# Performance work log

Measured on AMD Instinct MI355X. Metric: run time of the kernel, lower is better.

## Reference

```python
import math
import jax, jax.numpy as jnp
from jax import lax

D_MODEL = 1024
BATCH = 32
SEQ = 256
DEPTH = 4
DEC_BATCH = 8
DEC_SEQ = 4096
PAST_LEN = 256

GRID_W = 64
HEAD_DIM = 64
GQA_HEADS = 8
GQA_KV_HEADS = 2
GQA_GROUP = GQA_HEADS // GQA_KV_HEADS
GQA_WIDTH = GQA_HEADS * HEAD_DIM
CONV_WIDTH = D_MODEL // 4
DIFF_HEADS = 4
DIFF_QK_DIM = 32
DIFF_V_DIM = 2 * DIFF_QK_DIM
DIFF_WIDTH = DIFF_HEADS * DIFF_V_DIM
MIX_WIDTH = GQA_WIDTH + CONV_WIDTH + DIFF_WIDTH
IN_SIZES = (GQA_WIDTH, GQA_KV_HEADS * HEAD_DIM, GQA_KV_HEADS * HEAD_DIM,
            CONV_WIDTH, CONV_WIDTH, CONV_WIDTH,
            DIFF_HEADS * 2 * DIFF_QK_DIM, DIFF_HEADS * 2 * DIFF_QK_DIM, DIFF_WIDTH)
IN_WIDTH = sum(IN_SIZES)
D_FF = 2816
CONV_W = 3
Q_BLOCK = 128
ROPE_THETA = 10000.0
NORM_EPS = 1e-6
N_MOD = 6


def rms_norm(x, g):
    xf = x.astype(jnp.float32)
    y = xf * lax.rsqrt(jnp.mean(xf * xf, axis=-1, keepdims=True) + NORM_EPS)
    return (y * g.astype(jnp.float32)).astype(x.dtype)


def split_cols(z, sizes):
    out, s = [], 0
    for n in sizes:
        out.append(z[..., s:s + n])
        s += n
    return out


def dwconv3(x, w, b):
    t = x.shape[1]
    xp = jnp.pad(x, ((0, 0), (1, 1), (0, 0)))
    return xp[:, :t] * w[0] + xp[:, 1:t + 1] * w[1] + xp[:, 2:] * w[2] + b


def axial_rope_tables(n_rows, dim):
    row = jnp.repeat(jnp.arange(n_rows), GRID_W).astype(jnp.float32)
    col = jnp.tile(jnp.arange(GRID_W), n_rows).astype(jnp.float32)
    nf = dim // 4
    freqs = ROPE_THETA ** (-jnp.arange(nf, dtype=jnp.float32) / nf)
    ar = row[:, None] * freqs[None, :]
    ac = col[:, None] * freqs[None, :]
    ang = jnp.concatenate([ar, ar, ac, ac], axis=-1)
    return jnp.cos(ang), jnp.sin(ang)


def apply_rope(x, cos, sin):
    d = x.shape[-1]
    xr = x.reshape(*x.shape[:-1], 2, 2, d // 4)
    rot = jnp.stack([-xr[..., 1, :], xr[..., 0, :]], axis=-2).reshape(x.shape)
    bshape = (1, x.shape[1]) + (1,) * (x.ndim - 3) + (d,)
    return (x * cos.reshape(bshape) + rot * sin.reshape(bshape)).astype(x.dtype)


def over_query_blocks(fn, q):
    b, t = q.shape[:2]
    nb = t // Q_BLOCK
    qb = jnp.moveaxis(q.reshape(b, nb, Q_BLOCK, *q.shape[2:]), 1, 0)
    out = lax.map(fn, qb)
    return jnp.moveaxis(out, 0, 1).reshape(b, t, *out.shape[3:])


def gqa_attend(q, k, v):
    b, t = q.shape[:2]
    q5 = q.reshape(b, t, GQA_KV_HEADS, GQA_GROUP, HEAD_DIM)
    scale = HEAD_DIM ** -0.5

    def blk(qb):
        s = jnp.einsum('bqkgd,bskd->bkgqs', qb, k).astype(jnp.float32) * scale
        p = jax.nn.softmax(s, axis=-1).astype(v.dtype)
        return jnp.einsum('bkgqs,bskd->bqkgd', p, v)

    return over_query_blocks(blk, q5).reshape(b, t, GQA_WIDTH)


def diff_attend(q, k, v, lam):
    scale = DIFF_QK_DIM ** -0.5

    def blk(qb):
        s = jnp.einsum('bqhcd,bshcd->bhcqs', qb, k).astype(jnp.float32) * scale
        p = jax.nn.softmax(s, axis=-1)
        a = (p[:, :, 0] - lam * p[:, :, 1]).astype(v.dtype)
        return jnp.einsum('bhqs,bshd->bqhd', a, v)

    return over_query_blocks(blk, q)


def trunk_layer(x, cond, lam_init, rope, ctx, w_mod, b_mod, norm1_g, w_in, gqa_qn_g, gqa_kn_g,
                conv_w, conv_b, diff_qn_g, diff_kn_g, diff_lambda, diff_subln_g, w_out,
                norm2_g, ffn_up, ffn_conv_w, ffn_conv_b, ffn_down):
    b, t = x.shape[:2]
    mods = (jax.nn.silu(cond) @ w_mod + b_mod).reshape(cond.shape[0], 1, N_MOD, D_MODEL)
    sh1, sc1, g1, sh2, sc2, g2 = [mods[:, :, i] for i in range(N_MOD)]

    h = rms_norm(x, norm1_g) * (1 + sc1) + sh1
    z = h @ w_in
    qg, kg, vg, cb, cc, cu, qd, kd, vd = split_cols(z, IN_SIZES)
    qg = rms_norm(qg.reshape(b, t, GQA_HEADS, HEAD_DIM), gqa_qn_g)
    kg = rms_norm(kg.reshape(b, t, GQA_KV_HEADS, HEAD_DIM), gqa_kn_g)
    vg = vg.reshape(b, t, GQA_KV_HEADS, HEAD_DIM)
    qd = rms_norm(qd.reshape(b, t, DIFF_HEADS, 2, DIFF_QK_DIM), diff_qn_g)
    kd = rms_norm(kd.reshape(b, t, DIFF_HEADS, 2, DIFF_QK_DIM), diff_kn_g)
    vd = vd.reshape(b, t, DIFF_HEADS, DIFF_V_DIM)
    own = (kg, vg, kd, vd)

    if rope is None:
        kg_all, vg_all, kd_all, vd_all = kg, vg, kd, vd
    else:
        cos64, sin64, cos32, sin32 = rope
        qg = apply_rope(qg, cos64, sin64)
        qd = apply_rope(qd, cos32, sin32)
        ck_g, cv_g, ck_d, cv_d = ctx
        kg_all = jnp.concatenate([apply_rope(kg, cos64, sin64), ck_g.astype(kg.dtype)], axis=1)
        vg_all = jnp.concatenate([vg, cv_g.astype(vg.dtype)], axis=1)
        kd_all = jnp.concatenate([apply_rope(kd, cos32, sin32), ck_d.astype(kd.dtype)], axis=1)
        vd_all = jnp.concatenate([vd, cv_d.astype(vd.dtype)], axis=1)

    o_g = gqa_attend(qg, kg_all, vg_all)
    o_c = cb * dwconv3(cc * cu, conv_w, conv_b)
    lf = diff_lambda.astype(jnp.float32)
    lam = jnp.exp(jnp.sum(lf[0] * lf[1])) - jnp.exp(jnp.sum(lf[2] * lf[3])) + lam_init
    o_d = diff_attend(qd, kd_all, vd_all, lam)
    o_d = (rms_norm(o_d, diff_subln_g) * (1.0 - lam_init)).reshape(b, t, DIFF_WIDTH)
    x = x + g1 * (jnp.concatenate([o_g, o_c, o_d], axis=-1) @ w_out)

    h = rms_norm(x, norm2_g) * (1 + sc2) + sh2
    a, u = jnp.split(h @ ffn_up, 2, axis=-1)
    f = jax.nn.silu(dwconv3(a, ffn_conv_w, ffn_conv_b)) * u
    x = x + g2 * (f @ ffn_down)
    return x, own


def setup_inputs(seed: int = 0) -> dict:
    key = jax.random.key(seed)
    ks = jax.random.split(key, 32)
    f32 = jnp.float32
    nrm = lambda k, shape, s: jax.random.normal(k, shape, f32) * s
    return {
        'x_prompt': nrm(ks[0], (BATCH, SEQ, D_MODEL), 1.0),
        'x_sample': nrm(ks[1], (DEC_BATCH, DEC_SEQ, D_MODEL), 1.0),
        'cache_gqa_k': nrm(ks[2], (DEC_BATCH, DEPTH, PAST_LEN, GQA_KV_HEADS, HEAD_DIM), 1.0),
        'cache_gqa_v': nrm(ks[3], (DEC_BATCH, DEPTH, PAST_LEN, GQA_KV_HEADS, HEAD_DIM), 1.0),
        'cache_diff_k': nrm(ks[4], (DEC_BATCH, DEPTH, PAST_LEN, DIFF_HEADS, 2, DIFF_QK_DIM), 1.0),
        'cache_diff_v': nrm(ks[5], (DEC_BATCH, DEPTH, PAST_LEN, DIFF_HEADS, DIFF_V_DIM), 1.0),
        'c': nrm(ks[6], (DEC_BATCH, D_MODEL), 1.0),
        'c_ctx': nrm(ks[7], (D_MODEL,), 1.0),
        'w_mod': nrm(ks[8], (DEPTH, D_MODEL, N_MOD * D_MODEL), 0.5 * D_MODEL ** -0.5),
        'b_mod': nrm(ks[9], (DEPTH, N_MOD * D_MODEL), 0.01),
        'norm1_g': 1.0 + nrm(ks[10], (DEPTH, D_MODEL), 0.02),
        'w_in': nrm(ks[11], (DEPTH, D_MODEL, IN_WIDTH), D_MODEL ** -0.5),
        'gqa_qn_g': 1.0 + nrm(ks[12], (DEPTH, HEAD_DIM), 0.02),
        'gqa_kn_g': 1.0 + nrm(ks[13], (DEPTH, HEAD_DIM), 0.02),
        'conv_w': nrm(ks[14], (DEPTH, CONV_W, CONV_WIDTH), CONV_W ** -0.5),
        'conv_b': nrm(ks[15], (DEPTH, CONV_WIDTH), 0.01),
        'diff_qn_g': 1.0 + nrm(ks[16], (DEPTH, DIFF_QK_DIM), 0.02),
        'diff_kn_g': 1.0 + nrm(ks[17], (DEPTH, DIFF_QK_DIM), 0.02),
        'diff_lambda': nrm(ks[18], (DEPTH, 4, DIFF_QK_DIM), 0.1),
        'diff_subln_g': 1.0 + nrm(ks[19], (DEPTH, DIFF_V_DIM), 0.02),
        'w_out': nrm(ks[20], (DEPTH, MIX_WIDTH, D_MODEL), MIX_WIDTH ** -0.5),
        'norm2_g': 1.0 + nrm(ks[21], (DEPTH, D_MODEL), 0.02),
        'ffn_up': nrm(ks[22], (DEPTH, D_MODEL, 2 * D_FF), D_MODEL ** -0.5),
        'ffn_conv_w': nrm(ks[23], (DEPTH, CONV_W, D_FF), CONV_W ** -0.5),
        'ffn_conv_b': nrm(ks[24], (DEPTH, D_FF), 0.01),
        'ffn_down': nrm(ks[25], (DEPTH, D_FF, D_MODEL), D_FF ** -0.5),
    }


def reference(x_prompt, x_sample, cache_gqa_k, cache_gqa_v, cache_diff_k, cache_diff_v, c, c_ctx,
              w_mod, b_mod, norm1_g, w_in, gqa_qn_g, gqa_kn_g, conv_w, conv_b, diff_qn_g,
              diff_kn_g, diff_lambda, diff_subln_g, w_out, norm2_g, ffn_up, ffn_conv_w,
              ffn_conv_b, ffn_down):
    def layer_weights(l):
        return (w_mod[l], b_mod[l], norm1_g[l], w_in[l], gqa_qn_g[l], gqa_kn_g[l], conv_w[l],
                conv_b[l], diff_qn_g[l], diff_kn_g[l], diff_lambda[l], diff_subln_g[l], w_out[l],
                norm2_g[l], ffn_up[l], ffn_conv_w[l], ffn_conv_b[l], ffn_down[l])

    xp = x_prompt
    cond_ctx = c_ctx[None, :]
    ks_g, vs_g, ks_d, vs_d = [], [], [], []
    for l in range(DEPTH):
        lam_init = 0.8 - 0.6 * math.exp(-0.3 * l)
        xp, (kg, vg, kd, vd) = trunk_layer(xp, cond_ctx, lam_init, None, None, *layer_weights(l))
        ks_g.append(kg)
        vs_g.append(vg)
        ks_d.append(kd)
        vs_d.append(vd)
    new_gqa_k = jnp.stack(ks_g, axis=1)
    new_gqa_v = jnp.stack(vs_g, axis=1)
    new_diff_k = jnp.stack(ks_d, axis=1)
    new_diff_v = jnp.stack(vs_d, axis=1)

    n_rows = x_sample.shape[1] // GRID_W
    cos64, sin64 = axial_rope_tables(n_rows, HEAD_DIM)
    cos32, sin32 = axial_rope_tables(n_rows, DIFF_QK_DIM)
    rope = (cos64, sin64, cos32, sin32)
    xs = x_sample
    for l in range(DEPTH):
        lam_init = 0.8 - 0.6 * math.exp(-0.3 * l)
        ctx = (cache_gqa_k[:, l], cache_gqa_v[:, l], cache_diff_k[:, l], cache_diff_v[:, l])
        xs, _ = trunk_layer(xs, c, lam_init, rope, ctx, *layer_weights(l))

    return (xp, xs, new_gqa_k, new_gqa_v, new_diff_k, new_diff_v)
```

## Files before the change

kernel.hip:

```cpp
#include <hip/hip_runtime.h>
#include <hip/hip_cooperative_groups.h>
#include <cstdio>
#include <cstdint>
#include <cmath>
namespace cg = cooperative_groups;

#define LAS __attribute__((address_space(3)))
#define GAS __attribute__((address_space(1)))
typedef unsigned short bf16_t;
typedef short bf16x8 __attribute__((ext_vector_type(8)));
typedef short s16x4 __attribute__((ext_vector_type(4)));
typedef float f32x4 __attribute__((ext_vector_type(4)));
typedef float f32x16 __attribute__((ext_vector_type(16)));
typedef unsigned u32x4 __attribute__((ext_vector_type(4)));
typedef unsigned u32x2 __attribute__((ext_vector_type(2)));
typedef float f32x2 __attribute__((ext_vector_type(2)));
typedef __bf16 bf16x2_t __attribute__((ext_vector_type(2)));

__device__ __forceinline__ unsigned cvtpk(float lo, float hi) { f32x2 v = {lo, hi}; bf16x2_t b = __builtin_convertvector(v, bf16x2_t); return __builtin_bit_cast(unsigned, b); }
__device__ __forceinline__ int opaque_tid() { int t = threadIdx.x; asm volatile("" : "+v"(t)); return t; }
__device__ __forceinline__ float bf2f(unsigned short u) { return __uint_as_float(((unsigned)u) << 16); }

constexpr int DM = 1024, DEPTH = 4, NCOND = 9;
constexpr int M_CTX = 8192, M_ALL = 40960, NTM = 160;
// ... 462 lines not shown
            asm volatile("" : "+v"(negm)); } \
        float ps0 = 0.f, ps1 = 0.f; \
        _Pragma("unroll") for (int r = 0; r < 16; ++r) { P0[r] = __builtin_amdgcn_exp2f(P0[r]); P1[r] = __builtin_amdgcn_exp2f(P1[r]); ps0 += P0[r]; ps1 += P1[r]; } \
        l += ps0 + ps1; \
        _Pragma("unroll") for (int s = 0; s < 2; ++s) { u32x4 a4, b4; \
            a4.x = cvtpk(P0[8 * s + 0], P0[8 * s + 1]); a4.y = cvtpk(P0[8 * s + 2], P0[8 * s + 3]); a4.z = cvtpk(P0[8 * s + 4], P0[8 * s + 5]); a4.w = cvtpk(P0[8 * s + 6], P0[8 * s + 7]); \
            b4.x = cvtpk(P1[8 * s + 0], P1[8 * s + 1]); b4.y = cvtpk(P1[8 * s + 2], P1[8 * s + 3]); b4.z = cvtpk(P1[8 * s + 4], P1[8 * s + 5]); b4.w = cvtpk(P1[8 * s + 6], P1[8 * s + 7]); \
            pkn[s] = __builtin_bit_cast(bf16x8, a4); pkn[2 + s] = __builtin_bit_cast(bf16x8, b4); } } while (0)
#define ATT_STEP(P0, P1, N0, N1, T) do { \
        const bool more = (T) + 1 < NT, more2 = (T) + 2 < NT; \
        if (more2 && kload) kreg = *(const GAS u32x4*)(kg + (size_t)ATT_TI((T) + 2) * 64 * KROWB); \
        if (more) vreg = *(const GAS u32x4*)(vg + (size_t)ATT_TI((T) + 1) * 64 * 128); \
        float fsc = 1.f; bool resc; bf16x8 pkn[4]; \
        if (!YORD) { ATT_MPART(N0, N1, T); __builtin_amdgcn_sched_barrier(0); ATT_VPART(P0, P1, N0, N1); } \
        else { ATT_VPART(P0, P1, N0, N1); __builtin_amdgcn_sched_barrier(0); ATT_MPART(N0, N1, T); \
            if (__builtin_expect(resc, 0)) { _Pragma("unroll") for (int r = 0; r < 16; ++r) { o[0][r] *= fsc; o[1][r] *= fsc; } } } \
        _Pragma("unroll") for (int s = 0; s < 4; ++s) pk[s] = pkn[s]; \
        if (more2 && kload) *(LAS u32x4*)(Kb + ((T) & 1) * KBUF + kdst) = kreg; \
        if (more) *(LAS u32x4*)(Vb + vs_next + vdst) = vreg; \
        __syncthreads(); \
        vs_prev = vs_cur; vs_cur = vs_next; vs_next = (vs_next == 2 * VBUF) ? 0 : vs_next + VBUF; } while (0)
    f32x16 n0, n1;
    for (int t = 0; t < NT; t += 2) {
        ATT_STEP(p0, p1, n0, n1, t);
        ATT_STEP(n0, n1, p0, p1, t + 1);
    }
    {
        LAS const char* vb_ = Vb + vs_prev + vfo;
#pragma unroll
        for (int s_ = 0; s_ < 4; ++s_) {
#pragma unroll
            for (int db_ = 0; db_ < 2; ++db_) {
                const s16x4 lo_ = vtr(vb_ + (16 * s_) * ATT_VS + db_ * 64), hi_ = vtr(vb_ + (16 * s_ + 8) * ATT_VS + db_ * 64);
                const bf16x8 vf_ = __builtin_shufflevector(lo_, hi_, 0, 1, 2, 3, 4, 5, 6, 7);
                o[db_] = __builtin_amdgcn_mfma_f32_32x32x16_bf16(vf_, pk[s_], o[db_], 0, 0, 0);
            }
        }
    }
    __syncthreads();
#undef ATT_STEP
#undef ATT_TI
#undef ATT_VPART
#undef ATT_MPART
    lsum = xhalf_sum(l);
}

__device__ __forceinline__ void store_ot(const f32x16 (&o)[2], bf16_t* dst  , int h) {
#pragma unroll
    for (int db = 0; db < 2; ++db)
#pragma unroll
        for (int g = 0; g < 4; ++g) { u32x2 w; w.x = cvtpk(o[db][4 * g], o[db][4 * g + 1]); w.y = cvtpk(o[db][4 * g + 2], o[db][4 * g + 3]); *(GAS u32x2*)(dst + 32 * db + 8 * g + 4 * h) = w; }
}

struct AttnArgs { const bf16_t *QG, *QD, *KG, *VG, *KD, *VD, *CB, *PB; bf16_t* MIX; const float* conv_w; const float* conv_b; const float* subln_g; float lam, lam_init; };

__device__ __forceinline__ void attn_gqa_unit(const AttnArgs& A, LAS char* lds, int lat, int seq, int qh, int qb) {
    const int tid_ = opaque_tid(); const int wave = __builtin_amdgcn_readfirstlane(tid_ >> 6), lane = tid_ & 63, r32 = lane & 31, h = lane >> 5;
    const long R = lat ? 8192L + (long)SLAT * seq : 256L * seq; const int S = lat ? SLAT : 256;
    const size_t grow0 = (lat ? 8192 + (size_t)4096 * seq : (size_t)256 * seq) + 256 * qb + 32 * wave;
    const int kvh = qh >> 2;
    f32x16 o[2]; float ls;
    int NT = S / 64; asm volatile("" : "+s"(NT)); const int tst = (int)((((blockIdx.x >> 3) & 31) * NT) >> 5);
    if (wave < 4) flash_pass<64, false>(A.QG + grow0 * 512 + 64 * qh, 512, A.KG + (R * 2 + (long)kvh * S) * 64, A.VG + (R * 2 + (long)kvh * S) * 64, NT, tst, lds, o, ls);
    else flash_pass<64, true>(A.QG + grow0 * 512 + 64 * qh, 512, A.KG + (R * 2 + (long)kvh * S) * 64, A.VG + (R * 2 + (long)kvh * S) * 64, NT, tst, lds, o, ls);
    const float inv = 1.f / ls;
#pragma unroll
    for (int r = 0; r < 16; ++r) { o[0][r] *= inv; o[1][r] *= inv; }
    store_ot(o, A.MIX + (grow0 + r32) * 1024 + 64 * qh, h);
}
__device__ __forceinline__ void attn_diff_unit(const AttnArgs& A, LAS char* lds, int lat, int seq, int hd, int qb) {
    const int tid_ = opaque_tid(); const int wave = __builtin_amdgcn_readfirstlane(tid_ >> 6), lane = tid_ & 63, r32 = lane & 31, h = lane >> 5;
    const long R = lat ? 8192L + (long)SLAT * seq : 256L * seq; const int S = lat ? SLAT : 256;
    const size_t grow0 = (lat ? 8192 + (size_t)4096 * seq : (size_t)256 * seq) + 256 * qb + 32 * wave;
    f32x16 o0[2], o1[2]; float l0, l1;
    const bf16_t* V = A.VD + (R * 4 + (long)hd * S) * 64;
    int NT = S / 64; asm volatile("" : "+s"(NT)); const int tst = (int)((((blockIdx.x >> 3) & 31) * NT) >> 5);
    if (wave < 4) { flash_pass<32, false>(A.QD + grow0 * 256 + 64 * hd, 256, A.KD + (R * 8 + (long)(hd * 2) * S) * 32, V, NT, tst, lds, o0, l0);
        flash_pass<32, false>(A.QD + grow0 * 256 + 64 * hd + 32, 256, A.KD + (R * 8 + (long)(hd * 2 + 1) * S) * 32, V, NT, tst, lds, o1, l1); }
    else { flash_pass<32, true>(A.QD + grow0 * 256 + 64 * hd, 256, A.KD + (R * 8 + (long)(hd * 2) * S) * 32, V, NT, tst, lds, o0, l0);
        flash_pass<32, true>(A.QD + grow0 * 256 + 64 * hd + 32, 256, A.KD + (R * 8 + (long)(hd * 2 + 1) * S) * 32, V, NT, tst, lds, o1, l1); }
    const float i0 = 1.f / l0, i1 = A.lam / l1;
    float ss = 0.f;
#pragma unroll
    for (int db = 0; db < 2; ++db)
#pragma unroll
        for (int r = 0; r < 16; ++r) { const float v = o0[db][r] * i0 - o1[db][r] * i1; o0[db][r] = v; ss += v * v; }
    ss = xhalf_sum(ss);
    const float rstd = rsqrtf(ss * (1.f / 64.f) + EPS) * (1.f - A.lam_init);
#pragma unroll
    for (int db = 0; db < 2; ++db)
#pragma unroll
        for (int g = 0; g < 4; ++g) { const f32x4 g4 = *(const GAS f32x4*)(A.subln_g + 32 * db + 8 * g + 4 * h);
#pragma unroll
            for (int e = 0; e < 4; ++e) o0[db][4 * g + e] *= rstd * g4[e]; }
    store_ot(o0, A.MIX + (grow0 + r32) * 1024 + 768 + 64 * hd, h);
}

__device__ __forceinline__ void attn_phase(const AttnArgs& A, LAS char* lds, int G) {
    for (int u = blockIdx.x; u < 1920; u += G) {
        if (u < 512) { const int b = u & 7, r = u >> 3; attn_diff_unit(A, lds, 1, b, r >> 4, r & 15); }
        else if (u < 1536) { const int v = u - 512, b = v & 7, r = v >> 3; attn_gqa_unit(A, lds, 1, b, r & 7, r >> 3); }
        else if (u < 1664) { const int w = u - 1536; attn_diff_unit(A, lds, 0, w >> 2, w & 3, 0); }
        else { const int w = u - 1664; attn_gqa_unit(A, lds, 0, w >> 3, w & 7, 0); }
    }
    const int tid_c = opaque_tid();
    for (int idx = blockIdx.x * 512 + tid_c; idx < M_ALL * 32; idx += G * 512) {
        const int row = idx >> 5, c8 = (idx & 31) * 8;
        int t, S; if (row < M_CTX) { t = row & 255; S = 256; } else { t = (row - M_CTX) & 4095; S = 4096; }
        const u32x4 z = {0, 0, 0, 0};
        const u32x4 pc = *(const GAS u32x4*)(A.PB + (size_t)row * 256 + c8);
        const u32x4 pp = t > 0 ? *(const GAS u32x4*)(A.PB + (size_t)(row - 1) * 256 + c8) : z;
        const u32x4 pn = t < S - 1 ? *(const GAS u32x4*)(A.PB + (size_t)(row + 1) * 256 + c8) : z;
        const u32x4 cb = *(const GAS u32x4*)(A.CB + (size_t)row * 256 + c8);
        float res[8];
#pragma unroll
        for (int j = 0; j < 8; ++j) {
            const int sh = (j & 1) * 16;
            const float a = __uint_as_float(((pp[j >> 1] >> sh) & 0xffffu) << 16), b = __uint_as_float(((pc[j >> 1] >> sh) & 0xffffu) << 16), c = __uint_as_float(((pn[j >> 1] >> sh) & 0xffffu) << 16);
            const float g = __uint_as_float(((cb[j >> 1] >> sh) & 0xffffu) << 16);
            const int cc = c8 + j;
            res[j] = g * (A.conv_w[cc] * a + A.conv_w[256 + cc] * b + A.conv_w[512 + cc] * c + A.conv_b[cc]);
        }
        u32x4 w; w.x = cvtpk(res[0], res[1]); w.y = cvtpk(res[2], res[3]); w.z = cvtpk(res[4], res[5]); w.w = cvtpk(res[6], res[7]);
        *(GAS u32x4*)(A.MIX + (size_t)row * 1024 + 512 + c8) = w;
    }
}

__device__ __forceinline__ int sigma_map(int type, int i) {
    if (type == 1) return 8 * ((i >> 2) & 3) + 4 * (i >> 4) + (i & 3);
    if (type == 2) return 16 * ((i >> 3) & 1) + 8 * (i >> 4) + (i & 7);
    return i;
}
__device__ __forceinline__ void in_group(int g, int& Lbase, int& type) {
    const int pn = g >> 3, bj = (g >> 2) & 1, wc = g & 3;
    if (pn < 2) { Lbase = 64 * (4 * pn + wc) + 32 * bj; type = 0; }
    else if (pn == 2) { Lbase = (wc < 2 ? 512 + 64 * wc : 640 + 64 * (wc - 2)) + 32 * bj; type = 0; }
    else if (pn == 3) { Lbase = 768 + 128 * bj + 32 * wc; type = 1; }
    else if (pn < 6) { Lbase = 1024 + 256 * bj + 128 * (pn - 4) + 32 * wc; type = 1; }
    else if (pn < 8) { Lbase = (pn == 6 ? 1536 : 1792) + 64 * wc + 32 * bj; type = 2; }
    else { Lbase = 2048 + 64 * wc + 32 * bj; type = 1; }
}
__device__ __forceinline__ void transpose_item(const float* W, int K, int N, bf16_t* WT, int k0, int nphys0, int Lbase, int type, LAS float* scr, int lane) {
#pragma unroll 8
    for (int i = 0; i < 32; ++i) { const int kk = 2 * i + (lane >> 5); scr[kk * 33 + (lane & 31)] = ((const GAS float*)W)[(size_t)(k0 + kk) * N + Lbase + (lane & 31)]; }
    asm volatile("s_waitcnt lgkmcnt(0)" ::: "memory");
    const int c = lane & 7;
#pragma unroll
    for (int j = 0; j < 4; ++j) { const int n = (lane >> 3) + 8 * j; const LAS float* s = scr + (8 * c) * 33 + sigma_map(type, n);
        u32x4 o; o.x = cvtpk(s[0 * 33], s[1 * 33]); o.y = cvtpk(s[2 * 33], s[3 * 33]); o.z = cvtpk(s[4 * 33], s[5 * 33]); o.w = cvtpk(s[6 * 33], s[7 * 33]);
        *(GAS u32x4*)(WT + (size_t)(nphys0 + n) * K + k0 + 8 * c) = o; }
    asm volatile("s_waitcnt lgkmcnt(0)" ::: "memory");
}

struct Params {
    const float *x_prompt, *x_sample, *cache_gk, *cache_gv, *cache_dk, *cache_dv, *c, *c_ctx;
    const float *w_mod, *b_mod, *norm1_g, *w_in, *gqa_qn_g, *gqa_kn_g, *conv_w, *conv_b, *diff_qn_g, *diff_kn_g, *diff_lambda, *diff_subln_g, *w_out, *norm2_g, *ffn_up, *ffn_conv_w, *ffn_conv_b, *ffn_down;
// ... 166 lines not shown
            const unsigned og = xb_add(&bar[XB_TOP], 1u);
            const unsigned tg = og / nx;
            if (og + 1u == (tg + 1u) * nx) xb_add(&bar[XB_TOPGEN], 1u);
            else XB_SPIN(xb_ld(&bar[XB_TOPGEN]) == tg, bar);
            __builtin_amdgcn_fence(__ATOMIC_ACQUIRE, "agent");
            xb_add(&bar[XB_XGEN(b.x)], 1u);
            asm volatile("s_waitcnt vmcnt(0)" ::: "memory");
        } else {
            XB_SPIN(xb_ld(&bar[XB_XGEN(b.x)]) == gen, bar);
            __builtin_amdgcn_fence(__ATOMIC_ACQUIRE, "agent");
            asm volatile("s_waitcnt vmcnt(0)" ::: "memory");
        }
    }
    __syncthreads();
}

__global__ void __launch_bounds__(512, 2) fwd_kernel(Params P) {
    extern __shared__ __attribute__((aligned(16))) unsigned char lds_raw[];
    LAS unsigned char* lds = (LAS unsigned char*)lds_raw;
    cg::grid_group grid = cg::this_grid();
    const int G = gridDim.x;
    volatile LAS unsigned* bst = (volatile LAS unsigned*)(lds + MISC_OFF);
    if (threadIdx.x < 2) bst[threadIdx.x] = 0u;
    __syncthreads();
    XcdBarrier bar = xcd_barrier_post((unsigned*)(P.ws + WS_CTL), bst);
    int ph = 0;
#define PHASE_BEGIN if (ph >= P.ph_lo && ph < P.ph_hi) { unsigned char* ws = P.ws; float* outp = P.out; asm volatile("" : "+s"(ws), "+s"(outp));
#define PHASE_END   if (ph + 1 < P.ph_hi) { if (ph == 0) grid.sync(); else xcd_barrier(bar); } } ++ph;
    PHASE_BEGIN
#ifndef SKIP_PRO
        prologue(P, lds, G);
#endif
    PHASE_END
    for (int l = 0; l < DEPTH; ++l) {
        PHASE_BEGIN
            const float* xin_ctx = l == 0 ? P.x_prompt : outp; const float* xin_lat = l == 0 ? P.x_sample : outp + (size_t)M_CTX * DM;
            norm_phase(xin_ctx, xin_lat, P.norm1_g + l * DM, (const float*)(ws + WS_MODS) + (size_t)l * NCOND * 6144, 0, (bf16_t*)(ws + WS_XN), G);
            cache_phase(P, l, G);
        PHASE_END
        PHASE_BEGIN {
            const float* MISC = (const float*)(ws + WS_MISC);
            pg8::Gemm g{(const bf16_t*)(ws + WS_XN), (const bf16_t*)(ws + WS_WIN) + (size_t)l * INW * 1024, M_ALL, INW, 1024}; pg8::StaticOrder S; S.init(M_ALL, INW, G, blockIdx.x);
            EpiIn E{l, P.gqa_qn_g + l * 64, P.gqa_kn_g + l * 64, P.diff_qn_g + l * 32, P.diff_kn_g + l * 32, MISC + MI_R64C, MISC + MI_R64S, MISC + MI_R32C, MISC + MI_R32S,
                    (bf16_t*)(ws + WS_QG), (bf16_t*)(ws + WS_QD), (bf16_t*)(ws + WS_KG), (bf16_t*)(ws + WS_VG), (bf16_t*)(ws + WS_KD), (bf16_t*)(ws + WS_VD), (bf16_t*)(ws + WS_CB), (bf16_t*)(ws + WS_PB), outp};
#ifndef SKIP_IN
            pg8::gemm_phase(lds, lds + XCH_OFF, g, S, E);
#endif
        } PHASE_END
        PHASE_BEGIN {
            const float* MISC = (const float*)(ws + WS_MISC);
            AttnArgs A{(const bf16_t*)(ws + WS_QG), (const bf16_t*)(ws + WS_QD), (const bf16_t*)(ws + WS_KG), (const bf16_t*)(ws + WS_VG), (const bf16_t*)(ws + WS_KD), (const bf16_t*)(ws + WS_VD),
                       (const bf16_t*)(ws + WS_CB), (const bf16_t*)(ws + WS_PB), (bf16_t*)(ws + WS_XN), P.conv_w + l * 768, P.conv_b + l * 256, P.diff_subln_g + l * 64, MISC[MI_LAM + l], P.lam_init[l]};
#ifndef SKIP_ATT
            attn_phase(A, (LAS char*)lds, G);
#endif
        } PHASE_END
        PHASE_BEGIN {
            const float* xin_ctx = l == 0 ? P.x_prompt : outp; const float* xin_lat = l == 0 ? P.x_sample : outp + (size_t)M_CTX * DM;
            pg8::Gemm g{(const bf16_t*)(ws + WS_XN), (const bf16_t*)(ws + WS_WOUT) + (size_t)l * 1024 * 1024, M_ALL, 1024, 1024}; pg8::StaticOrder S; S.init(M_ALL, 1024, G, blockIdx.x);
            EpiRes E{xin_ctx, xin_lat, outp, (const float*)(ws + WS_MODS) + (size_t)l * NCOND * 6144 + 2 * 1024};
#ifndef SKIP_RES
            pg8::gemm_phase(lds, lds + XCH_OFF, g, S, E);
#endif
        } PHASE_END
        PHASE_BEGIN
            norm_phase(outp, outp + (size_t)M_CTX * DM, P.norm2_g + l * DM, (const float*)(ws + WS_MODS) + (size_t)l * NCOND * 6144, 3, (bf16_t*)(ws + WS_XN), G);
        PHASE_END
        PHASE_BEGIN {
            float* EPb = (float*)(ws + WS_EDGE);
            pg8::Gemm g{(const bf16_t*)(ws + WS_XN), (const bf16_t*)(ws + WS_WUP) + (size_t)l * UPW * 1024, M_ALL, UPW, 1024}; pg8::StaticOrder S; S.init(M_ALL, UPW, G, blockIdx.x);
            EpiUp E{P.ffn_conv_w + (size_t)l * 3 * DFF, P.ffn_conv_b + (size_t)l * DFF, (bf16_t*)(ws + WS_U), EPb, EPb + EDGE_ELEMS, EPb + 2 * EDGE_ELEMS};
#ifndef SKIP_UP
            pg8::gemm_phase(lds, lds + XCH_OFF, g, S, E);
#endif
        } PHASE_END
        PHASE_BEGIN {
            float* EPb = (float*)(ws + WS_EDGE);
            fixup_phase(P.ffn_conv_w + (size_t)l * 3 * DFF, (bf16_t*)(ws + WS_U), EPb, EPb + EDGE_ELEMS, EPb + 2 * EDGE_ELEMS, G);
        } PHASE_END
        PHASE_BEGIN {
            pg8::Gemm g{(const bf16_t*)(ws + WS_U), (const bf16_t*)(ws + WS_WDN) + (size_t)l * 1024 * DFF, M_ALL, 1024, DFF}; pg8::StaticOrder S; S.init(M_ALL, 1024, G, blockIdx.x);
            EpiRes E{outp, outp + (size_t)M_CTX * DM, outp, (const float*)(ws + WS_MODS) + (size_t)l * NCOND * 6144 + 5 * 1024};
#ifndef SKIP_RES
            pg8::gemm_phase(lds, lds + XCH_OFF, g, S, E);
#endif
        } PHASE_END
    }
}

constexpr int N_PHASES = 1 + DEPTH * 8;
#ifndef N_LAUNCH_SPLIT
#define N_LAUNCH_SPLIT 0
#endif

extern "C" void kernel_launch(void* const* d_in, const int* in_sizes, int n_in, void* d_out, int out_size, void* d_ws, size_t ws_size, hipStream_t stream) {
    static int grid = 0;
    if (grid == 0) {
        if (n_in != 26 || ws_size < WS_END) { fprintf(stderr, "kernel_launch: unexpected n_in %d or ws_size %zu (< %zu)\n", n_in, ws_size, (size_t)WS_END); grid = -1; return; }
        int dev = 0, cus = 0, per_cu = 0;
        hipGetDevice(&dev); hipDeviceGetAttribute(&cus, hipDeviceAttributeMultiprocessorCount, dev);
        hipFuncSetAttribute((const void*)fwd_kernel, hipFuncAttributeMaxDynamicSharedMemorySize, LDS_BYTES);
        hipOccupancyMaxActiveBlocksPerMultiprocessor(&per_cu, (const void*)fwd_kernel, 512, LDS_BYTES);
        if (per_cu < 1) { fprintf(stderr, "kernel_launch: occupancy query gives %d\n", per_cu); per_cu = 1; }
        (void)hipGetLastError();
        grid = cus * 1;
    }
    if (grid < 0) return;
// ... 16 lines not shown
```

Measured before the change: 8.062 ms.

## Replace GQA attention unit with software-pipelined flash kernel using direct-to-LDS DMA

Swaps the GQA head attention path for a new hand-scheduled flash-attention routine. It uses global_load_lds to stream K/V into a triple-buffered LDS ring and interleaves the QK^T MFMAs with the previous tile's PV MFMAs and exp work. It also uses a lazy rescale threshold so the running max is only updated when it grows past a bound, and stages output through LDS for coalesced 16-byte stores. This aims to hide memory latency and softmax cost behind matrix work, at the price of heavy inline asm, manual scheduling and a larger LDS footprint that must fit the persistent kernel's allocation. The differential-attention units keep the old path.

```diff
diff --git a/kernel.hip b/kernel.hip
--- a/kernel.hip
+++ b/kernel.hip
@@ -538,21 +538,233 @@
         for (int g = 0; g < 4; ++g) { u32x2 w; w.x = cvtpk(o[db][4 * g], o[db][4 * g + 1]); w.y = cvtpk(o[db][4 * g + 2], o[db][4 * g + 3]); *(GAS u32x2*)(dst + 32 * db + 8 * g + 4 * h) = w; }
 }
 
+#include <hip/hip_bf16.h>
+namespace attn64 {
+using bf16=__hip_bfloat16;
+using bf16x8=__attribute__((ext_vector_type(8)))short;
+using s16x4=__attribute__((ext_vector_type(4)))short;
+using f32x16=__attribute__((ext_vector_type(16)))float;
+using u32x4=__attribute__((ext_vector_type(4)))unsigned;
+constexpr int D=64;
+constexpr int NW=8,QBLK=32,QB=QBLK*NW,KVBLK=64;
+
+__device__ __forceinline__ int crow(int r,int hi){return (r&3)+8*(r>>2)+4*hi;}
+#define SBAR() __builtin_amdgcn_sched_barrier(0)
+__device__ __forceinline__ void cmask(f32x16&p0,f32x16&p1,int jb,int qrel,int hi){
+  const float NEG=-INFINITY; int kb=64*jb+4*hi;
+  #pragma unroll
+  for(int r=0;r<16;++r){int kv=kb+(r&3)+8*(r>>2); if(kv>qrel)p0[r]=NEG; if(kv+32>qrel)p1[r]=NEG;}
+}
+
+constexpr int NSLOT=3, SLOTB=8192;
+constexpr int LDS_K=0, LDS_V=NSLOT*SLOTB, LDS_WS=2*NSLOT*SLOTB, LDS_OST=LDS_WS+NW*64*4, LDS_BYTES=LDS_OST+NW*4096;
+constexpr float C2=0.125f*1.4426950408889634f;
+__device__ __forceinline__ void glds16(const void*gsrc,unsigned lds_dst){unsigned keep;
+  asm volatile("s_mov_b32 %0, m0\n\ts_mov_b32 m0, %2\n\ts_nop 0\n\tglobal_load_lds_dwordx4 %1, off\n\ts_mov_b32 m0, %0":"=&s"(keep):"v"(gsrc),"s"(lds_dst):"memory");}
+__device__ __forceinline__ float max3f(float a,float b,float c){float r;asm("v_max3_f32 %0, %1, %2, %3":"=v"(r):"v"(a),"v"(b),"v"(c));return r;}
+__device__ __forceinline__ float max2f(float a,float b){float r;asm("v_max_f32_e32 %0, %1, %2":"=v"(r):"v"(a),"v"(b));return r;}
+__device__ __forceinline__ float fadd_s(float a,float b){float r;asm("v_add_f32_e32 %0, %1, %2":"=v"(r):"v"(a),"v"(b));return r;}
+__device__ __forceinline__ float fsub_s(float a,float b){float r;asm("v_sub_f32_e32 %0, %1, %2":"=v"(r):"v"(a),"v"(b));return r;}
+typedef float f32x2_t __attribute__((ext_vector_type(2))); typedef __bf16 bf16x2_t __attribute__((ext_vector_type(2)));
+__device__ __forceinline__ unsigned cvtpk_s(float lo,float hi){f32x2_t v={lo,hi};bf16x2_t b=__builtin_convertvector(v,bf16x2_t);return __builtin_bit_cast(unsigned,b);}
+#define WAIT_BAR(N) asm volatile("s_waitcnt vmcnt(" #N ") lgkmcnt(0)\n\ts_barrier":::"memory")
+
+__device__ __forceinline__ void qkt(f32x16&p0,f32x16&p1,const char*Kslot,const bf16x8*qr,const f32x16&negm,int r32,int hi){
+  const char*kb=Kslot+hi*1024+r32*16;
+  #pragma unroll
+  for(int d0=0;d0<4;++d0){
+    const bf16x8 b0=*reinterpret_cast<const bf16x8*>(kb+d0*2048);
+    const bf16x8 b1=*reinterpret_cast<const bf16x8*>(kb+d0*2048+512);
+    if(d0==0){p0=__builtin_amdgcn_mfma_f32_32x32x16_bf16(b0,qr[0],negm,0,0,0);p1=__builtin_amdgcn_mfma_f32_32x32x16_bf16(b1,qr[0],negm,0,0,0);}
+    else{p0=__builtin_amdgcn_mfma_f32_32x32x16_bf16(b0,qr[d0],p0,0,0,0);p1=__builtin_amdgcn_mfma_f32_32x32x16_bf16(b1,qr[d0],p1,0,0,0);}}
+}
+typedef __attribute__((address_space(3))) const char* lds_cptr;
+typedef short v4i16_t __attribute__((ext_vector_type(4)));
+__device__ __forceinline__ void kload8(bf16x8*kf,lds_cptr kp){
+  kf[0]=*(const __attribute__((address_space(3))) bf16x8*)(kp);      kf[1]=*(const __attribute__((address_space(3))) bf16x8*)(kp+512);
+  kf[2]=*(const __attribute__((address_space(3))) bf16x8*)(kp+2048); kf[3]=*(const __attribute__((address_space(3))) bf16x8*)(kp+2560);
+  kf[4]=*(const __attribute__((address_space(3))) bf16x8*)(kp+4096); kf[5]=*(const __attribute__((address_space(3))) bf16x8*)(kp+4608);
+  kf[6]=*(const __attribute__((address_space(3))) bf16x8*)(kp+6144); kf[7]=*(const __attribute__((address_space(3))) bf16x8*)(kp+6656);
+}
+__device__ __forceinline__ void kload2(bf16x8*kf,lds_cptr kp,int j){ kf[2*j]=*(const __attribute__((address_space(3))) bf16x8*)(kp+j*2048); kf[2*j+1]=*(const __attribute__((address_space(3))) bf16x8*)(kp+j*2048+512); }
+__device__ __forceinline__ s16x4 vtr(lds_cptr p){ return __builtin_bit_cast(s16x4,__builtin_amdgcn_ds_read_tr16_b64_v4i16((__attribute__((address_space(3))) v4i16_t*)p)); }
+__device__ __forceinline__ float rowmax(const f32x16&p0,const f32x16&p1){
+  float a=max3f(p0[0],p0[1],p1[0]),b=max3f(p0[2],p0[3],p1[1]);a=max3f(a,p1[2],p1[3]);
+  #pragma unroll
+  for(int r=4;r<16;r+=4){a=max3f(a,p0[r],p0[r+1]);b=max3f(b,p0[r+2],p0[r+3]);a=max3f(a,p1[r],p1[r+1]);b=max3f(b,p1[r+2],p1[r+3]);}
+  const float m=max2f(a,b);
+  auto rr=__builtin_amdgcn_permlane32_swap(__float_as_uint(m),__float_as_uint(m),false,false);
+  return max2f(__uint_as_float(rr[0]),__uint_as_float(rr[1]));
+}
+__device__ __forceinline__ void pv(f32x16*o,int vb,bf16x8 pa0,bf16x8 pa1,bf16x8 pa2,bf16x8 pa3){
+  #pragma unroll
+  for(int d0=0;d0<2;++d0){s16x4 lo[4],hi[4];
+    #pragma unroll
+    for(int ks=0;ks<4;++ks){
+      asm volatile("ds_read_b64_tr_b16 %0,%1 offset:%c2":"=&v"(lo[ks]):"v"(vb),"i"(d0*4096+ks*1024):"memory");
+      asm volatile("ds_read_b64_tr_b16 %0,%1 offset:%c2":"=&v"(hi[ks]):"v"(vb),"i"(d0*4096+ks*1024+512):"memory");}
+    asm volatile("s_waitcnt lgkmcnt(0)":::"memory");SBAR();
+    #define PK(k) (bf16x8){lo[k][0],lo[k][1],lo[k][2],lo[k][3],hi[k][0],hi[k][1],hi[k][2],hi[k][3]}
+    o[d0]=__builtin_amdgcn_mfma_f32_32x32x16_bf16(pa0,PK(0),o[d0],0,0,0);
+    o[d0]=__builtin_amdgcn_mfma_f32_32x32x16_bf16(pa1,PK(1),o[d0],0,0,0);
+    o[d0]=__builtin_amdgcn_mfma_f32_32x32x16_bf16(pa2,PK(2),o[d0],0,0,0);
+    o[d0]=__builtin_amdgcn_mfma_f32_32x32x16_bf16(pa3,PK(3),o[d0],0,0,0);
+    #undef PK
+  }
+}
+
+#ifndef ATTN_STORE16
+#define ATTN_STORE16(p,v) (*(GAS u32x4*)(p)=(v))
+#endif
+template<int THRL> __device__ __forceinline__ void attn_unit(const bf16*Qw0,int qp,const bf16*__restrict__ Kh,const bf16*__restrict__ Vh,int kvp,int NT,bf16*Ow0,int op,char*shm){
+  const int tid=opaque_tid(),lane=tid&63,r32=lane&31,hi=lane>>5; const int wid=__builtin_amdgcn_readfirstlane(tid>>6);
+  const bf16*Qw=Qw0+(long)(wid*QBLK)*qp;
+  const unsigned lds0=(unsigned)(uintptr_t)shm;
+  float*wsf=(float*)(shm+LDS_WS)+wid*64;
+  const bf16*ksrc=Kh+(long)lane*kvp+wid*8;
+  const bf16*vsrc=Vh+(long)(16*(wid&3)+(lane>>2))*kvp+(wid>>2)*32+(lane&3)*8;
+  const unsigned kdst=lds0+LDS_K+wid*1024, vdst=lds0+LDS_V+wid*1024;
+  #define DMA_K(t,slot) glds16(ksrc+(long)(t)*KVBLK*kvp,(unsigned)__builtin_amdgcn_readfirstlane(kdst+(slot)))
+  #define DMA_V(t,slot) glds16(vsrc+(long)(t)*KVBLK*kvp,(unsigned)__builtin_amdgcn_readfirstlane(vdst+(slot)))
+  const int vb0=(int)(lds0+LDS_V)+((lane>>4)&1)*32+(lane&3)*8+(4*hi+((lane&15)>>2))*64;
+  const char*Kbase=shm+LDS_K; bf16x8 kf[8];
+  const lds_cptr shm3=(lds_cptr)shm; const lds_cptr kp0=shm3+LDS_K+hi*1024+r32*16; const lds_cptr vp0=shm3+LDS_V+((lane>>4)&1)*32+(lane&3)*8+(4*hi+((lane&15)>>2))*64;
+  DMA_K(0,0);DMA_V(0,0);DMA_K(1,SLOTB);
+  bf16x8 qr[4];
+  #pragma unroll
+  for(int d0=0;d0<4;++d0)qr[d0]=*(const GAS bf16x8*)(&Qw[(long)r32*qp+d0*16+hi*8]);
+  float mhat=0.f,l_reg=0.f;f32x16 o[2];o[0]=f32x16{};o[1]=f32x16{};f32x16 negm=f32x16{};asm volatile("":"+v"(negm));
+  #define CMASK(P0,P1,t) do{}while(0)
+  bool resc=false;
+  #define START(P0,P1) do{ const float rm=rowmax(P0,P1); resc=false; \
+    { const float dl=rm; mhat=fadd_s(mhat,dl); \
+      _Pragma("unroll") for(int r=0;r<16;++r){P0[r]=fsub_s(P0[r],dl);P1[r]=fsub_s(P1[r],dl);} \
+      _Pragma("unroll") for(int r=0;r<16;++r)negm[r]=-mhat; asm volatile("":"+v"(negm)); } \
+    _Pragma("unroll") for(int r=0;r<16;++r)P0[r]=__builtin_amdgcn_exp2f(P0[r]); }while(0)
+  #define RESC() do{ if(resc){ asm volatile("s_waitcnt lgkmcnt(0)":::"memory"); \
+      _Pragma("unroll") for(int d_=0;d_<2;++d_) _Pragma("unroll") for(int r=0;r<16;++r)o[d_][r]*=wsf[crow(r,hi)]; } }while(0)
+  f32x16 pA0,pA1,pB0,pB1;
+  int sl_prev=0,sl_cur=0,sl_next=SLOTB;
+  #define ROT() do{sl_prev=sl_cur;sl_cur=sl_next;sl_next=(sl_next==(NSLOT-1)*SLOTB)?0:sl_next+SLOTB;}while(0)
+  DMA_K(2,2*SLOTB);
+  WAIT_BAR(3);
+  qkt(pA0,pA1,Kbase,qr,negm,r32,hi);asm volatile("s_nop 15\n\ts_nop 7":"+v"(pA0),"+v"(pA1));CMASK(pA0,pA1,0);
+  START(pA0,pA1);
+  _Pragma("unroll") for(int r=0;r<16;++r)pA1[r]=__builtin_amdgcn_exp2f(pA1[r]);
+  WAIT_BAR(0);
+  DMA_K(3,0);DMA_V(1,SLOTB);
+  ROT();
+  kload8(kf,kp0+sl_cur);
+  WAIT_BAR(2);
+  s16x4 vlo[8],vhi[8]; u32x4 pw0,pw1,pw2,pw3;
+  #define PKW(P,B) cvtpk_s(P[B],P[B+1])
+  #define PAF(k) __builtin_bit_cast(bf16x8,pw##k)
+  #define VFR(i) (bf16x8){vlo[i][0],vlo[i][1],vlo[i][2],vlo[i][3],vhi[i][0],vhi[i][1],vhi[i][2],vhi[i][3]}
+  #define PIN(x) asm volatile("":"+v"(x))
+  #define MX3(a,b,c) __builtin_fmaxf(__builtin_fmaxf((a),(b)),(c))
+  #define GAPA(MF,A0,A1,A2,A3,W0,W1,PW) do{ MF; sacc+=A0; sacc+=A1; sacc+=A2; sacc+=A3; PIN(sacc); W0; W1; PIN(PW); SBAR(); }while(0)
+  #define EX(v) __builtin_amdgcn_exp2f(v)
+  #define GAPB(MF,X,B) do{ MF; X[B]=EX(X[B]); X[B+1]=EX(X[B+1]); X[B+2]=EX(X[B+2]); X[B+3]=EX(X[B+3]); PIN(X); SBAR(); }while(0)
+  #define VRD(i) do{ vlo[i]=vtr(vp_+(((i)>>2)*4096+((i)&3)*1024)); vhi[i]=vtr(vp_+(((i)>>2)*4096+((i)&3)*1024+512)); }while(0)
+  #define KRD(G,j) do{ if(G){ kload2(kf,kp0+sl_next,j); SBAR(); } }while(0)
+  #define STEP(C0,C1,P0,P1,t,GK,GV,GL) do{ SBAR(); \
+    const lds_cptr vp_=vp0+sl_prev; \
+    VRD(0); SBAR(); float sacc=(P0[0]+P0[1]); \
+    GAPA(C0=__builtin_amdgcn_mfma_f32_32x32x16_bf16(kf[0],qr[0],negm,0,0,0), P0[2],P0[3],P0[4],P0[5],     pw0[0]=PKW(P0,0), pw0[1]=PKW(P0,2), pw0); \
+    VRD(4); SBAR(); GAPA(C1=__builtin_amdgcn_mfma_f32_32x32x16_bf16(kf[1],qr[0],negm,0,0,0), P0[6],P0[7],P0[8],P0[9],     pw0[2]=PKW(P0,4), pw0[3]=PKW(P0,6), pw0); \
+    VRD(1); SBAR(); GAPA(C0=__builtin_amdgcn_mfma_f32_32x32x16_bf16(kf[2],qr[1],C0,0,0,0),   P0[10],P0[11],P0[12],P0[13], pw1[0]=PKW(P0,8), pw1[1]=PKW(P0,10), pw1); \
+    VRD(5); SBAR(); GAPA(C1=__builtin_amdgcn_mfma_f32_32x32x16_bf16(kf[3],qr[1],C1,0,0,0),   P0[14],P0[15],P1[0],P1[1],   pw1[2]=PKW(P0,12),pw1[3]=PKW(P0,14), pw1); \
+    VRD(2); SBAR(); GAPA(C0=__builtin_amdgcn_mfma_f32_32x32x16_bf16(kf[4],qr[2],C0,0,0,0),   P1[2],P1[3],P1[4],P1[5],     pw2[0]=PKW(P1,0), pw2[1]=PKW(P1,2), pw2); \
+    VRD(6); SBAR(); GAPA(C1=__builtin_amdgcn_mfma_f32_32x32x16_bf16(kf[5],qr[2],C1,0,0,0),   P1[6],P1[7],P1[8],P1[9],     pw2[2]=PKW(P1,4), pw2[3]=PKW(P1,6), pw2); \
+    VRD(3); SBAR(); GAPA(C0=__builtin_amdgcn_mfma_f32_32x32x16_bf16(kf[6],qr[3],C0,0,0,0),   P1[10],P1[11],P1[12],P1[13], pw3[0]=PKW(P1,8), pw3[1]=PKW(P1,10), pw3); \
+    VRD(7); SBAR(); GAPA(C1=__builtin_amdgcn_mfma_f32_32x32x16_bf16(kf[7],qr[3],C1,0,0,0),   P1[14],P1[15],0.f,0.f,       pw3[2]=PKW(P1,12),pw3[3]=PKW(P1,14), pw3); \
+    l_reg+=sacc; \
+    if(GK){DMA_K((t)+3,sl_cur);} if(GV){DMA_V((t)+1,sl_next);} \
+    CMASK(C0,C1,t); \
+    { float a=MX3(C0[0],C0[1],C1[0]),b=MX3(C0[2],C0[3],C1[1]); a=MX3(a,C1[2],C1[3]); \
+      _Pragma("unroll") for(int r=4;r<16;r+=4){a=MX3(a,C0[r],C0[r+1]);b=MX3(b,C0[r+2],C0[r+3]);a=MX3(a,C1[r],C1[r+1]);b=MX3(b,C1[r+2],C1[r+3]);} \
+      float rm=__builtin_fmaxf(a,b); { auto rr=__builtin_amdgcn_permlane32_swap(__float_as_uint(rm),__float_as_uint(rm),false,false); rm=__builtin_fmaxf(__uint_as_float(rr[0]),__uint_as_float(rr[1])); } \
+      resc=false; \
+      if(__builtin_expect(__any(rm>(float)THRL),0)){ const float dl=__builtin_fmaxf(rm,0.f); mhat+=dl; \
+        _Pragma("unroll") for(int r=0;r<16;++r){C0[r]-=dl;C1[r]-=dl;} \
+        _Pragma("unroll") for(int r=0;r<16;++r)negm[r]=-mhat; asm volatile("":"+v"(negm)); \
+        const float f=__builtin_amdgcn_exp2f(-dl); l_reg*=f; if(hi==0)wsf[r32]=f; resc=true; } } \
+    SBAR(); \
+    GAPB(o[0]=__builtin_amdgcn_mfma_f32_32x32x16_bf16(PAF(0),VFR(0),o[0],0,0,0), C0,0); \
+    GAPB(o[1]=__builtin_amdgcn_mfma_f32_32x32x16_bf16(PAF(0),VFR(4),o[1],0,0,0), C0,4); \
+    KRD(GL,0); GAPB(o[0]=__builtin_amdgcn_mfma_f32_32x32x16_bf16(PAF(1),VFR(1),o[0],0,0,0), C0,8); \
+    KRD(GL,1); GAPB(o[1]=__builtin_amdgcn_mfma_f32_32x32x16_bf16(PAF(1),VFR(5),o[1],0,0,0), C0,12); \
+    KRD(GL,2); GAPB(o[0]=__builtin_amdgcn_mfma_f32_32x32x16_bf16(PAF(2),VFR(2),o[0],0,0,0), C1,0); \
+    KRD(GL,3); GAPB(o[1]=__builtin_amdgcn_mfma_f32_32x32x16_bf16(PAF(2),VFR(6),o[1],0,0,0), C1,4); \
+    GAPB(o[0]=__builtin_amdgcn_mfma_f32_32x32x16_bf16(PAF(3),VFR(3),o[0],0,0,0), C1,8); \
+    GAPB(o[1]=__builtin_amdgcn_mfma_f32_32x32x16_bf16(PAF(3),VFR(7),o[1],0,0,0), C1,12); \
+    }while(0)
+  int t=1;
+  #undef CMASK
+  #define CMASK(P0,P1,t) do{}while(0)
+  for(;t+5<NT;t+=2){
+    STEP(pB0,pB1,pA0,pA1,t,true,true,true);     WAIT_BAR(2); RESC(); ROT();
+    STEP(pA0,pA1,pB0,pB1,t+1,true,true,true);   WAIT_BAR(2); RESC(); ROT();
+  }
+  #undef CMASK
+  #define CMASK(P0,P1,t) do{}while(0)
+  #define ENDW(tt) do{ if((tt)+3<NT){WAIT_BAR(2);} else if((tt)+2<NT){WAIT_BAR(1);} else {WAIT_BAR(0);} }while(0)
+  for(;t+1<NT;t+=2){
+    STEP(pB0,pB1,pA0,pA1,t,(t+3<NT),(t+1<NT),(t+1<NT));       ENDW(t);   RESC(); ROT();
+    STEP(pA0,pA1,pB0,pB1,t+1,(t+4<NT),(t+2<NT),(t+2<NT));     ENDW(t+1); RESC(); ROT();
+  }
+  STEP(pB0,pB1,pA0,pA1,NT-1,false,false,false); RESC();
+  { float sacc=pB0[0]+pB0[1]; _Pragma("unroll") for(int r=2;r<16;++r)sacc+=pB0[r]; _Pragma("unroll") for(int r=0;r<16;++r)sacc+=pB1[r]; l_reg+=sacc;
+    pw0=(u32x4){PKW(pB0,0),PKW(pB0,2),PKW(pB0,4),PKW(pB0,6)};pw1=(u32x4){PKW(pB0,8),PKW(pB0,10),PKW(pB0,12),PKW(pB0,14)};pw2=(u32x4){PKW(pB1,0),PKW(pB1,2),PKW(pB1,4),PKW(pB1,6)};pw3=(u32x4){PKW(pB1,8),PKW(pB1,10),PKW(pB1,12),PKW(pB1,14)};
+    SBAR(); pv(o,vb0+sl_cur,PAF(0),PAF(1),PAF(2),PAF(3)); }
+  #undef PKW
+  #undef PAF
+  #undef VFR
+  #undef PIN
+  #undef MX3
+  #undef GAPA
+  #undef GAPB
+  #undef EX
+  #undef VRD
+  #undef KRD
+  #undef STEP
+  #undef ENDW
+  {auto rr=__builtin_amdgcn_permlane32_swap(__float_as_uint(l_reg),__float_as_uint(l_reg),false,false);l_reg=__uint_as_float(rr[0])+__uint_as_float(rr[1]);}
+  if(hi==0)wsf[32+r32]=l_reg;asm volatile("s_waitcnt lgkmcnt(0)":::"memory");
+  float rli[16];
+  #pragma unroll
+  for(int r=0;r<16;++r)rli[r]=__builtin_amdgcn_rcpf(wsf[32+crow(r,hi)]);
+  bf16*Ow=Ow0+(long)(wid*QBLK)*op;
+  { bf16*stg=(bf16*)(shm+LDS_OST)+wid*2048;
+    #pragma unroll
+    for(int r=0;r<16;++r){const int orow=crow(r,hi);
+      #pragma unroll
+      for(int d0=0;d0<2;++d0)stg[orow*64+d0*32+r32]=__float2bfloat16(o[d0][r]*rli[r]);}
+    asm volatile("s_waitcnt lgkmcnt(0)":::"memory");
+    #pragma unroll
+    for(int i=0;i<4;++i){const int row=i*8+(lane>>3),ch=lane&7; const u32x4 v=*(const u32x4*)(stg+row*64+ch*8); ATTN_STORE16(Ow+(long)row*op+ch*8,v);} }
+  asm volatile("s_waitcnt lgkmcnt(0)\n\ts_barrier":::"memory");
+  #undef DMA_K
+  #undef DMA_V
+  #undef CMASK
+  #undef START
+  #undef RESC
+  #undef ROT
+}
+#undef SBAR
+#undef WAIT_BAR
+}
+
 struct AttnArgs { const bf16_t *QG, *QD, *KG, *VG, *KD, *VD, *CB, *PB; bf16_t* MIX; const float* conv_w; const float* conv_b; const float* subln_g; float lam, lam_init; };
 
-__device__ __forceinline__ void attn_gqa_unit(const AttnArgs& A, LAS char* lds, int lat, int seq, int qh, int qb) {
-    const int tid_ = opaque_tid(); const int wave = __builtin_amdgcn_readfirstlane(tid_ >> 6), lane = tid_ & 63, r32 = lane & 31, h = lane >> 5;
+__device__ __forceinline__ void attn_gqa_unit(const AttnArgs& A, LAS char* lds, char* lds_generic, int lat, int seq, int qh, int qb) {
     const long R = lat ? 8192L + (long)SLAT * seq : 256L * seq; const int S = lat ? SLAT : 256;
-    const size_t grow0 = (lat ? 8192 + (size_t)4096 * seq : (size_t)256 * seq) + 256 * qb + 32 * wave;
+    const size_t grow0 = (lat ? 8192 + (size_t)4096 * seq : (size_t)256 * seq) + 256 * qb;
     const int kvh = qh >> 2;
-    f32x16 o[2]; float ls;
-    int NT = S / 64; asm volatile("" : "+s"(NT)); const int tst = (int)((((blockIdx.x >> 3) & 31) * NT) >> 5);
-    if (wave < 4) flash_pass<64, false>(A.QG + grow0 * 512 + 64 * qh, 512, A.KG + (R * 2 + (long)kvh * S) * 64, A.VG + (R * 2 + (long)kvh * S) * 64, NT, tst, lds, o, ls);
-    else flash_pass<64, true>(A.QG + grow0 * 512 + 64 * qh, 512, A.KG + (R * 2 + (long)kvh * S) * 64, A.VG + (R * 2 + (long)kvh * S) * 64, NT, tst, lds, o, ls);
-    const float inv = 1.f / ls;
-#pragma unroll
-    for (int r = 0; r < 16; ++r) { o[0][r] *= inv; o[1][r] *= inv; }
-    store_ot(o, A.MIX + (grow0 + r32) * 1024 + 64 * qh, h);
+    int NT = S / 64; asm volatile("" : "+s"(NT));
+    typedef attn64::bf16 abf;
+    attn64::attn_unit<8>((const abf*)(A.QG + grow0 * 512 + 64 * qh), 512, (const abf*)(A.KG + (R * 2 + (long)kvh * S) * 64), (const abf*)(A.VG + (R * 2 + (long)kvh * S) * 64), 64, NT,
+                         (abf*)(A.MIX + grow0 * 1024 + 64 * qh), 1024, lds_generic);
 }
 __device__ __forceinline__ void attn_diff_unit(const AttnArgs& A, LAS char* lds, int lat, int seq, int hd, int qb) {
     const int tid_ = opaque_tid(); const int wave = __builtin_amdgcn_readfirstlane(tid_ >> 6), lane = tid_ & 63, r32 = lane & 31, h = lane >> 5;
@@ -582,12 +794,12 @@
     store_ot(o0, A.MIX + (grow0 + r32) * 1024 + 768 + 64 * hd, h);
 }
 
-__device__ __forceinline__ void attn_phase(const AttnArgs& A, LAS char* lds, int G) {
+__device__ __forceinline__ void attn_phase(const AttnArgs& A, LAS char* lds, char* lds_generic, int G) {
     for (int u = blockIdx.x; u < 1920; u += G) {
         if (u < 512) { const int b = u & 7, r = u >> 3; attn_diff_unit(A, lds, 1, b, r >> 4, r & 15); }
-        else if (u < 1536) { const int v = u - 512, b = v & 7, r = v >> 3; attn_gqa_unit(A, lds, 1, b, r & 7, r >> 3); }
+        else if (u < 1536) { const int v = u - 512, b = v & 7, r = v >> 3; attn_gqa_unit(A, lds, lds_generic, 1, b, r & 7, r >> 3); }
         else if (u < 1664) { const int w = u - 1536; attn_diff_unit(A, lds, 0, w >> 2, w & 3, 0); }
-        else { const int w = u - 1664; attn_gqa_unit(A, lds, 0, w >> 3, w & 7, 0); }
+        else { const int w = u - 1664; attn_gqa_unit(A, lds, lds_generic, 0, w >> 3, w & 7, 0); }
     }
     const int tid_c = opaque_tid();
     for (int idx = blockIdx.x * 512 + tid_c; idx < M_ALL * 32; idx += G * 512) {
@@ -860,7 +1072,7 @@
             AttnArgs A{(const bf16_t*)(ws + WS_QG), (const bf16_t*)(ws + WS_QD), (const bf16_t*)(ws + WS_KG), (const bf16_t*)(ws + WS_VG), (const bf16_t*)(ws + WS_KD), (const bf16_t*)(ws + WS_VD),
                        (const bf16_t*)(ws + WS_CB), (const bf16_t*)(ws + WS_PB), (bf16_t*)(ws + WS_XN), P.conv_w + l * 768, P.conv_b + l * 256, P.diff_subln_g + l * 64, MISC[MI_LAM + l], P.lam_init[l]};
 #ifndef SKIP_ATT
-            attn_phase(A, (LAS char*)lds, G);
+            attn_phase(A, (LAS char*)lds, (char*)lds_raw, G);
 #endif
         } PHASE_END
         PHASE_BEGIN {
```

After: 7.797 ms. -3.3%, faster.
